# Kernel tuning notes

Hardware: AMD Instinct MI355X
Metric: run time of the kernel (lower is better)

## Reference

```python
import math
import jax, jax.numpy as jnp
from jax import lax

D_MODEL = 1024
BATCH = 16
SEQ = 256
DEPTH = 2
DEC_BATCH = 2
DEC_SEQ = 2048
PAST_LEN = 256

GRID_W = 64
N_MIXERS = 2
N_ATTN_LAYERS = (DEPTH + 1) // 2
N_SSM_LAYERS = DEPTH // 2
N_HEADS = 16
N_KV_HEADS = 4
HEAD_DIM = D_MODEL // N_HEADS
Q_PER_KV = N_HEADS // N_KV_HEADS
QKV_DIM = (N_HEADS + 2 * N_KV_HEADS) * HEAD_DIM
WINDOW = 128
BLOCK = 128
ATTN_SCALE = HEAD_DIM ** -0.5
ROPE_BASE = 10000.0
GROUP_CH = 16
N_GROUPS = D_MODEL // GROUP_CH
STATE_DIM = 64
D_FF = 4 * D_MODEL
N_MOD = 6
RMS_EPS = 1e-6
NEG_INF = -1e30


def _rmsnorm(x, g):
    x32 = x.astype(jnp.float32)
    y = x32 * lax.rsqrt(jnp.mean(x32 * x32, axis=-1, keepdims=True) + RMS_EPS)
    return (y * g.astype(jnp.float32)).astype(x.dtype)


def _modulation(cvec, w_mod, b_mod):
    return jnp.split(jax.nn.silu(cvec) @ w_mod + b_mod, N_MOD, axis=-1)


def _modulate(x, g, shift, scale):
    return _rmsnorm(x, g) * (1 + scale) + shift


def _mlp(h, w1, w2):
    a = jax.nn.relu(h @ w1)
    return (a * a) @ w2


def _split_qkv(qkv):
    b, l = qkv.shape[:2]
    q = qkv[..., :N_HEADS * HEAD_DIM].reshape(b, l, N_HEADS, HEAD_DIM)
    k = qkv[..., N_HEADS * HEAD_DIM:(N_HEADS + N_KV_HEADS) * HEAD_DIM].reshape(b, l, N_KV_HEADS, HEAD_DIM)
    v = qkv[..., (N_HEADS + N_KV_HEADS) * HEAD_DIM:].reshape(b, l, N_KV_HEADS, HEAD_DIM)
    return q, k, v


def _grid_positions(n_tokens):
    rows = n_tokens // GRID_W
    row = jnp.repeat(jnp.arange(rows, dtype=jnp.float32), GRID_W)
    col = jnp.tile(jnp.arange(GRID_W, dtype=jnp.float32), rows)
    return row, col


def _rotate(x, ang):
    cos = jnp.cos(ang)[None, :, None, :].astype(x.dtype)
    sin = jnp.sin(ang)[None, :, None, :].astype(x.dtype)
    x1, x2 = jnp.split(x, 2, axis=-1)
    return jnp.concatenate([x1 * cos - x2 * sin, x1 * sin + x2 * cos], axis=-1)


def _axial_rope(x, row, col):
    n_freq = HEAD_DIM // 4
    freqs = ROPE_BASE ** (-jnp.arange(n_freq, dtype=jnp.float32) / n_freq)
    half = HEAD_DIM // 2
    return jnp.concatenate([_rotate(x[..., :half], row[:, None] * freqs),
                            _rotate(x[..., half:], col[:, None] * freqs)], axis=-1)


def _sink_column(sink, lead_shape):
    s = sink.astype(jnp.float32).reshape((1,) * (len(lead_shape) - 3) + (N_KV_HEADS, Q_PER_KV, 1, 1))
    return jnp.broadcast_to(s, lead_shape + (1,))


def _context_attention(q, k, v, sink):
    b, l = q.shape[:2]
    nb = l // BLOCK
    qb = q.reshape(b, nb, BLOCK, N_KV_HEADS, Q_PER_KV, HEAD_DIM).transpose(1, 0, 2, 3, 4, 5)

    def one_block(q_blk):
        s = jnp.einsum('bqkgd,bckd->bkgqc', q_blk, k).astype(jnp.float32) * ATTN_SCALE
        logits = jnp.concatenate([s, _sink_column(sink, s.shape[:-1])], axis=-1)
        p = jax.nn.softmax(logits, axis=-1)[..., :-1].astype(v.dtype)
        o = jnp.einsum('bkgqc,bckd->bqkgd', p, v)
        return o.reshape(b, BLOCK, N_HEADS * HEAD_DIM)

    out = lax.map(one_block, qb)
    return out.transpose(1, 0, 2, 3).reshape(b, l, N_HEADS * HEAD_DIM)


def _latent_window_attention(q, k, v, k_ctx, v_ctx, sink):
    b, l = q.shape[:2]
    nb = l // BLOCK
    lc = k_ctx.shape[1]
    pad = ((0, 0), (BLOCK, BLOCK), (0, 0), (0, 0))
    kp = jnp.pad(k, pad).reshape(b, nb + 2, BLOCK, N_KV_HEADS, HEAD_DIM)
    vp = jnp.pad(v, pad).reshape(b, nb + 2, BLOCK, N_KV_HEADS, HEAD_DIM)
    kw = jnp.concatenate([kp[:, :-2], kp[:, 1:-1], kp[:, 2:]], axis=2)
    vw = jnp.concatenate([vp[:, :-2], vp[:, 1:-1], vp[:, 2:]], axis=2)
    qb = q.reshape(b, nb, BLOCK, N_KV_HEADS, Q_PER_KV, HEAD_DIM)
    s_win = jnp.einsum('bnqkgd,bnskd->bnkgqs', qb, kw).astype(jnp.float32) * ATTN_SCALE
    s_ctx = jnp.einsum('bnqkgd,bckd->bnkgqc', qb, k_ctx).astype(jnp.float32) * ATTN_SCALE
    r = jnp.arange(BLOCK)[:, None]
    j = jnp.arange(3 * BLOCK)[None, :]
    band = jnp.abs(j - BLOCK - r) <= WINDOW
    kpos = jnp.arange(nb)[:, None] * BLOCK - BLOCK + jnp.arange(3 * BLOCK)[None, :]
    valid = (kpos >= 0) & (kpos < l)
    mask = (band[None, :, :] & valid[:, None, :])[None, :, None, None]
    logits = jnp.concatenate([jnp.where(mask, s_win, NEG_INF), s_ctx,
                              _sink_column(sink, s_ctx.shape[:-1])], axis=-1)
    p = jax.nn.softmax(logits, axis=-1)
    p_win = p[..., :3 * BLOCK].astype(v.dtype)
    p_ctx = p[..., 3 * BLOCK:3 * BLOCK + lc].astype(v.dtype)
    o = (jnp.einsum('bnkgqs,bnskd->bnqkgd', p_win, vw)
         + jnp.einsum('bnkgqc,bckd->bnqkgd', p_ctx, v_ctx))
    return o.reshape(b, l, N_HEADS * HEAD_DIM)


def _complex_affine_combine(left, right):
    ar1, ai1, br1, bi1 = left
    ar2, ai2, br2, bi2 = right
    return (ar1 * ar2 - ai1 * ai2,
            ar1 * ai2 + ai1 * ar2,
            ar2 * br1 - ai2 * bi1 + br2,
            ar2 * bi1 + ai2 * br1 + bi2)


def _ssm_scan(u, lam_re, lam_im, log_dt, b_re, b_im, s0_re, s0_im, reverse):
    lam_re = lam_re.astype(jnp.float32)
    lam_im = lam_im.astype(jnp.float32)
    dt = jnp.exp(log_dt.astype(jnp.float32))[:, None]
    mag = jnp.exp(lam_re * dt)
    ang = lam_im * dt
    ab_re = mag * jnp.cos(ang)
    ab_im = mag * jnp.sin(ang)
    den = lam_re * lam_re + lam_im * lam_im
    num_re = ab_re - 1.0
    num_im = ab_im
    f_re = (num_re * lam_re + num_im * lam_im) / den
    f_im = (num_im * lam_re - num_re * lam_im) / den
    b_re = b_re.astype(jnp.float32)
    b_im = b_im.astype(jnp.float32)
    bb_re = f_re[..., None] * b_re - f_im[..., None] * b_im
    bb_im = f_re[..., None] * b_im + f_im[..., None] * b_re
    bu_re = jnp.einsum('blgc,gpc->blgp', u, bb_re)
    bu_im = jnp.einsum('blgc,gpc->blgp', u, bb_im)
    if reverse:
        bu_re = jnp.flip(bu_re, axis=1)
        bu_im = jnp.flip(bu_im, axis=1)
    s0_re = s0_re.astype(jnp.float32)
    s0_im = s0_im.astype(jnp.float32)
    first_re = ab_re * s0_re - ab_im * s0_im + bu_re[:, 0]
    first_im = ab_re * s0_im + ab_im * s0_re + bu_im[:, 0]
    bu_re = bu_re.at[:, 0].set(first_re)
    bu_im = bu_im.at[:, 0].set(first_im)
    a_re = jnp.broadcast_to(ab_re, bu_re.shape)
    a_im = jnp.broadcast_to(ab_im, bu_im.shape)
    _, _, s_re, s_im = lax.associative_scan(_complex_affine_combine, (a_re, a_im, bu_re, bu_im), axis=1)
    if reverse:
        s_re = jnp.flip(s_re, axis=1)
        s_im = jnp.flip(s_im, axis=1)
    return s_re, s_im


def _bidir_s5(h, s0, lam_re, lam_im, log_dt, b_re, b_im, c_re, c_im, d_skip, w_a, w_b):
    b, l, _ = h.shape
    u = h.astype(jnp.float32).reshape(b, l, N_GROUPS, GROUP_CH)
    y = u * d_skip.astype(jnp.float32).reshape(N_GROUPS, GROUP_CH)
    states = []
    for d in range(2):
        s_re, s_im = _ssm_scan(u, lam_re[d], lam_im[d], log_dt[d], b_re[d], b_im[d],
                               s0[:, d, 0], s0[:, d, 1], reverse=(d == 1))
        y = (y + jnp.einsum('blgp,gcp->blgc', s_re, c_re[d].astype(jnp.float32))
             - jnp.einsum('blgp,gcp->blgc', s_im, c_im[d].astype(jnp.float32)))
        states.append((s_re, s_im))
    y = jax.nn.gelu(y.reshape(b, l, D_MODEL).astype(h.dtype))
    return (y @ w_a) * jax.nn.sigmoid(y @ w_b), states


def setup_inputs(seed: int = 0) -> dict:
    key = jax.random.key(seed)
    ks = jax.random.split(key, 27)

    def nrm(k, shape, scale=1.0):
        return jax.random.normal(k, shape, jnp.float32) * scale

    lam_n = jnp.arange(STATE_DIM, dtype=jnp.float32)
    lam_re = -0.5 + nrm(ks[14], (N_SSM_LAYERS, 2, N_GROUPS, STATE_DIM), 0.01)
    lam_im = math.pi * lam_n + nrm(ks[15], (N_SSM_LAYERS, 2, N_GROUPS, STATE_DIM), 0.01)
    log_dt = jax.random.uniform(ks[16], (N_SSM_LAYERS, 2, N_GROUPS), jnp.float32,
                                math.log(1e-3), math.log(1e-1))
    return {
        "x_prompt": nrm(ks[0], (BATCH, SEQ, D_MODEL)),
        "x_sample": nrm(ks[1], (DEC_BATCH, DEC_SEQ, D_MODEL)),
        "cache_k": nrm(ks[2], (DEC_BATCH, N_ATTN_LAYERS, PAST_LEN, N_KV_HEADS, HEAD_DIM)),
        "cache_v": nrm(ks[3], (DEC_BATCH, N_ATTN_LAYERS, PAST_LEN, N_KV_HEADS, HEAD_DIM)),
        "state_ssm": nrm(ks[4], (DEC_BATCH, N_SSM_LAYERS, 2, 2, N_GROUPS, STATE_DIM), 0.1),
        "c": nrm(ks[5], (DEC_BATCH, D_MODEL)),
        "c_ctx": nrm(ks[6], (D_MODEL,)),
        "norm1_g": 1.0 + nrm(ks[7], (DEPTH, D_MODEL), 0.01),
        "norm2_g": 1.0 + nrm(ks[8], (DEPTH, D_MODEL), 0.01),
        "w_mod": nrm(ks[9], (DEPTH, D_MODEL, N_MOD * D_MODEL), 0.5 * D_MODEL ** -0.5),
        "b_mod": nrm(ks[10], (DEPTH, N_MOD * D_MODEL), 0.01),
        "w_qkv": nrm(ks[11], (N_ATTN_LAYERS, D_MODEL, QKV_DIM), D_MODEL ** -0.5),
        "w_o": nrm(ks[12], (N_ATTN_LAYERS, N_HEADS * HEAD_DIM, D_MODEL), (N_HEADS * HEAD_DIM) ** -0.5),
        "attn_sink": nrm(ks[13], (N_ATTN_LAYERS, N_HEADS), 0.5),
        "ssm_lam_re": lam_re,
        "ssm_lam_im": lam_im,
        "ssm_log_dt": log_dt,
        "ssm_b_re": nrm(ks[17], (N_SSM_LAYERS, 2, N_GROUPS, STATE_DIM, GROUP_CH), (2 * GROUP_CH) ** -0.5),
        "ssm_b_im": nrm(ks[18], (N_SSM_LAYERS, 2, N_GROUPS, STATE_DIM, GROUP_CH), (2 * GROUP_CH) ** -0.5),
        "ssm_c_re": nrm(ks[19], (N_SSM_LAYERS, 2, N_GROUPS, GROUP_CH, STATE_DIM), STATE_DIM ** -0.5),
        "ssm_c_im": nrm(ks[20], (N_SSM_LAYERS, 2, N_GROUPS, GROUP_CH, STATE_DIM), STATE_DIM ** -0.5),
        "ssm_d": nrm(ks[21], (N_SSM_LAYERS, D_MODEL)),
        "glu_w_a": nrm(ks[22], (N_SSM_LAYERS, D_MODEL, D_MODEL), D_MODEL ** -0.5),
        "glu_w_b": nrm(ks[23], (N_SSM_LAYERS, D_MODEL, D_MODEL), D_MODEL ** -0.5),
        "mlp_w1": nrm(ks[24], (DEPTH, D_MODEL, D_FF), D_MODEL ** -0.5),
        "mlp_w2": nrm(ks[25], (DEPTH, D_FF, D_MODEL), D_FF ** -0.5),
        "final_norm_g": 1.0 + nrm(ks[26], (D_MODEL,), 0.01),
    }


def reference(x_prompt, x_sample, cache_k, cache_v, state_ssm, c, c_ctx,
              norm1_g, norm2_g, w_mod, b_mod, w_qkv, w_o, attn_sink,
              ssm_lam_re, ssm_lam_im, ssm_log_dt, ssm_b_re, ssm_b_im, ssm_c_re, ssm_c_im,
              ssm_d, glu_w_a, glu_w_b, mlp_w1, mlp_w2, final_norm_g):
    xp = x_prompt
    xx = x_sample
    bp = xp.shape[0]
    row, col = _grid_positions(xx.shape[1])
    new_k, new_v, new_s = [], [], []
# ... rest of the reference not shown
```

## Files before the change

kernel.hip:

```cpp
#include <hip/hip_runtime.h>
#include <hip/hip_cooperative_groups.h>
#include <cstdio>
#include <cstdint>
namespace cg = cooperative_groups;

#define LAS __attribute__((address_space(3)))
typedef unsigned short bf16_t;
typedef short bf16x8 __attribute__((ext_vector_type(8)));
typedef float f32x4 __attribute__((ext_vector_type(4)));
typedef float f32x16 __attribute__((ext_vector_type(16)));
typedef float f32x2 __attribute__((ext_vector_type(2)));
typedef unsigned u32x4 __attribute__((ext_vector_type(4)));
typedef unsigned u32x2 __attribute__((ext_vector_type(2)));
typedef __bf16 bf16x2v __attribute__((ext_vector_type(2)));
#define DI __device__ __forceinline__

DI unsigned pk2(float a, float b) { f32x2 v = {a, b}; bf16x2v r = __builtin_convertvector(v, bf16x2v); return __builtin_bit_cast(unsigned, r); }
DI float bf2f(unsigned short u) { return __builtin_bit_cast(float, (unsigned)u << 16); }
DI float wave_sum(float v) {
#pragma unroll
    for (int o = 1; o < 64; o <<= 1) v += __shfl_xor(v, o);
    return v;
}

// ... 261 lines not shown
            for (int w = 0; w < 8; ++w) s += red[(w * 3 + v) * 64 + cc];
            ((float*)(ws + WS_MOD))[(l * 3 + v) * 6144 + n0 + cc] = s; }
    }
    {
        LAS float* scr = (LAS float*)(lds + 32768 + wid * 8704);
        const int gw = bid * 8 + wid, NGW = G * 8;
        constexpr int I_QKV = 16 * 48, I_O = 16 * 32, I_G = 16 * 32, I_1 = 16 * 128, I_2 = 64 * 32;
        constexpr int NIT = I_QKV + I_O + 2 * I_G + 2 * I_1 + 2 * I_2;
        for (int it = gw; it < NIT; it += NGW) {
            int r = it;
            if (r < I_QKV) { transpose_mat(P.in[11], 1024, 1536, (bf16_t*)(ws + WS_WQKV), r, scr, lane, 0); continue; } r -= I_QKV;
            if (r < I_O) { transpose_mat(P.in[12], 1024, 1024, (bf16_t*)(ws + WS_WO), r, scr, lane, 0); continue; } r -= I_O;
            if (r < I_G) { transpose_mat(P.in[22], 1024, 1024, (bf16_t*)(ws + WS_WGLU), r, scr, lane, 1); continue; } r -= I_G;
            if (r < I_G) { transpose_mat(P.in[23], 1024, 1024, (bf16_t*)(ws + WS_WGLU), r, scr, lane, 2); continue; } r -= I_G;
            if (r < 2 * I_1) { const int l = r / I_1; transpose_mat(P.in[24] + (size_t)l * D * FF, 1024, 4096, (bf16_t*)(ws + WS_W1) + (size_t)l * D * FF, r % I_1, scr, lane, 0); continue; } r -= 2 * I_1;
            { const int l = r / I_2; transpose_mat(P.in[25] + (size_t)l * D * FF, 4096, 1024, (bf16_t*)(ws + WS_W2) + (size_t)l * D * FF, r % I_2, scr, lane, 0); }
        }
    }
    const int gt = bid * 512 + tid, NGT = G * 512;
    for (int e = gt; e < 2 * 256 * 256; e += NGT) {
        const int tok = e >> 8, c = e & 255;
        ((bf16_t*)(ws + WS_KB))[(size_t)(T + tok) * 256 + c] = (bf16_t)(pk2(P.in[2][e], 0.f) & 0xffffu);
    }
    for (int e = gt; e < 2 * 256 * 256; e += NGT) {
        const int c = e >> 9, tok = e & 511;
        ((bf16_t*)(ws + WS_VT))[(size_t)c * KROWS + T + tok] = (bf16_t)(pk2(P.in[3][tok * 256 + c], 0.f) & 0xffffu);
    }
    for (int e = gt; e < 2048 * 32; e += NGT) {
        const int tp = e >> 5, k = e & 31, f = k & 15; const float pos = (k >> 4) ? (float)(tp & 63) : (float)(tp >> 6);
        const float freq = powf(10000.f, -(float)f / 16.f); const float ang = pos * freq;
        ((float*)(ws + WS_ROPE))[e] = cosf(ang); ((float*)(ws + WS_ROPE))[2048 * 32 + e] = sinf(ang);
    }
    for (int e = gt; e < 2 * 64 * 64; e += NGT) {
        const int dg = e >> 6, p = e & 63;
        const float dt = expf(P.in[16][dg]), lre = P.in[14][e], lim = P.in[15][e];
        const float mag = expf(lre * dt), ang = lim * dt; const float are = mag * cosf(ang), aim = mag * sinf(ang);
        const float den = lre * lre + lim * lim, nre = are - 1.f, nim = aim;
        const float fre = (nre * lre + nim * lim) / den, fim = (nim * lre - nre * lim) / den;
        ((float*)(ws + WS_ABAR))[e * 2] = are; ((float*)(ws + WS_ABAR))[e * 2 + 1] = aim;
        bf16_t* bbm = (bf16_t*)(ws + WS_BBM) + (size_t)dg * 128 * 16; bf16_t* ccm = (bf16_t*)(ws + WS_CCM) + (size_t)dg * 16 * 128;
        for (int c = 0; c < 16; ++c) {
            const float br = P.in[17][(size_t)e * 16 + c], bi = P.in[18][(size_t)e * 16 + c];
            bbm[p * 16 + c] = (bf16_t)(pk2(fre * br - fim * bi, 0.f) & 0xffffu);
            bbm[(64 + p) * 16 + c] = (bf16_t)(pk2(fre * bi + fim * br, 0.f) & 0xffffu);
            const float cr = P.in[19][((size_t)dg * 16 + c) * 64 + p], ci = P.in[20][((size_t)dg * 16 + c) * 64 + p];
            const int k = 4 * (p & 31) + 2 * (p >> 5);
            ccm[c * 128 + k] = (bf16_t)(pk2(cr, 0.f) & 0xffffu); ccm[c * 128 + k + 1] = (bf16_t)(pk2(-ci, 0.f) & 0xffffu);
        }
    }
}

template <int MODE>
DI void norm_phase(const Params& P, const float* gain, const float* modl, int sh_off, int sc_off) {
    const int tid = threadIdx.x, wid = tid >> 6, lane = tid & 63;
    float* X = (float*)(P.ws + WS_X); const float* P1 = (const float*)(P.ws + WS_P1); bf16_t* HB = (bf16_t*)(P.ws + WS_HB);
    for (int row = blockIdx.x * 8 + wid; row < T; row += gridDim.x * 8) {
        const float* src = (MODE == 0) ? (row < TCTX ? P.in[0] + (size_t)row * D : P.in[1] + (size_t)(row - TCTX) * D) : X + (size_t)row * D;
        f32x4 v[4]; float ss = 0.f;
#pragma unroll
        for (int j = 0; j < 4; ++j) { v[j] = *(const f32x4*)(src + 4 * lane + 256 * j);
            if (MODE >= 2) { v[j] += *(const f32x4*)(P1 + (size_t)row * D + 4 * lane + 256 * j); if (MODE == 2) *(f32x4*)(X + (size_t)row * D + 4 * lane + 256 * j) = v[j]; }
            ss += (v[j][0] * v[j][0] + v[j][1] * v[j][1]) + (v[j][2] * v[j][2] + v[j][3] * v[j][3]); }
        const float rinv = rsqrtf(wave_sum(ss) * (1.f / D) + 1e-6f);
        if (MODE == 3) {
#pragma unroll
            for (int j = 0; j < 4; ++j) { const f32x4 g = *(const f32x4*)(gain + 4 * lane + 256 * j); *(f32x4*)(P.out + (size_t)row * D + 4 * lane + 256 * j) = v[j] * rinv * g; }
        } else {
            const int vec = row < TCTX ? 0 : (row < TCTX + LLAT ? 1 : 2); const float* mv = modl + vec * 6144;
#pragma unroll
            for (int j = 0; j < 4; ++j) { const int c = 4 * lane + 256 * j; const f32x4 g = *(const f32x4*)(gain + c), sc = *(const f32x4*)(mv + sc_off + c), sh = *(const f32x4*)(mv + sh_off + c);
                const f32x4 h = (v[j] * rinv * g) * (sc + 1.f) + sh; u32x2 w; w.x = pk2(h[0], h[1]); w.y = pk2(h[2], h[3]); *(u32x2*)(HB + (size_t)row * D + c) = w; }
        }
    }
}

DI void attn_phase(const Params& P, LAS unsigned char* lds) {
    const int tid = threadIdx.x, wid = tid >> 6, lane = tid & 63, r = lane & 15, g4 = lane >> 4;
    const bf16_t* QB = (const bf16_t*)(P.ws + WS_QB); const bf16_t* KB = (const bf16_t*)(P.ws + WS_KB); const bf16_t* VT = (const bf16_t*)(P.ws + WS_VT); bf16_t* OB = (bf16_t*)(P.ws + WS_OB);
    const float LOG2E = 1.44269504089f, SC = 0.125f * 1.44269504089f;
    const int lrow = tid >> 3, lch = tid & 7;
    for (int u = blockIdx.x; u < 1024; u += gridDim.x) {
        int h, tok0, win0, nwin, ctx0, ipos0; bool lat;
        if (u < 512) { const int b = u >> 5; h = (u >> 1) & 15; const int n = u & 1; tok0 = 256 * b + 128 * n; win0 = 0; nwin = 0; ctx0 = 256 * b; lat = false; ipos0 = 0; }
        else { const int v = u - 512, b = v >> 8; h = (v >> 4) & 15; const int n = v & 15; const int tb = TCTX + LLAT * b; tok0 = tb + 128 * n;
            const int j0 = (128 * n - 128) < 0 ? 0 : (128 * n - 128), j1 = (128 * n + 256) > LLAT ? LLAT : (128 * n + 256);
            win0 = tb + j0; nwin = (j1 - j0) >> 6; ctx0 = T + 256 * b; lat = true; ipos0 = 128 * n - j0; }
        const int kvh = h >> 2, ntile = nwin + 4;
        const bf16_t* qp = QB + (size_t)(tok0 + 16 * wid + r) * D + h * 64 + 8 * g4;
        const bf16x8 qb0 = *(const bf16x8*)qp, qb1 = *(const bf16x8*)(qp + 32);
        float m_run = P.in[13][h] * LOG2E, l_run = (g4 == 0) ? 1.f : 0.f;
        f32x4 o[4];
#pragma unroll
        for (int dt = 0; dt < 4; ++dt) o[dt] = (f32x4){0.f, 0.f, 0.f, 0.f};
        const int iq = ipos0 + 16 * wid + r;
        u32x4 kreg, vreg;
        { const int tk = (0 < nwin) ? win0 : ctx0;
          kreg = *(const u32x4*)(KB + (size_t)(tk + lrow) * 256 + kvh * 64 + lch * 8); vreg = *(const u32x4*)(VT + (size_t)(kvh * 64 + lrow) * KROWS + tk + lch * 8); }
        *(LAS u32x4*)(lds + lrow * 144 + lch * 16) = kreg; *(LAS u32x4*)(lds + 9216 + lrow * 144 + lch * 16) = vreg;
        __syncthreads();
        for (int t = 0; t < ntile; ++t) {
            LAS unsigned char* Kb = lds + (t & 1) * 18432; LAS unsigned char* Vb = Kb + 9216;
            if (t + 1 < ntile) { const int tk = (t + 1 < nwin) ? win0 + 64 * (t + 1) : ctx0 + 64 * (t + 1 - nwin);
                kreg = *(const u32x4*)(KB + (size_t)(tk + lrow) * 256 + kvh * 64 + lch * 8); vreg = *(const u32x4*)(VT + (size_t)(kvh * 64 + lrow) * KROWS + tk + lch * 8); }
            f32x4 s[4];
#pragma unroll
            for (int kt = 0; kt < 4; ++kt) {
                const bf16x8 a0 = *(const LAS bf16x8*)(Kb + (16 * kt + r) * 144 + g4 * 16), a1 = *(const LAS bf16x8*)(Kb + (16 * kt + r) * 144 + 64 + g4 * 16);
                f32x4 z = {0.f, 0.f, 0.f, 0.f};
                z = __builtin_amdgcn_mfma_f32_16x16x32_bf16(a0, qb0, z, 0, 0, 0);
                s[kt] = __builtin_amdgcn_mfma_f32_16x16x32_bf16(a1, qb1, z, 0, 0, 0);
            }
            const bool masked = lat && (t < nwin);
            float mx = -3.0e38f;
#pragma unroll
            for (int kt = 0; kt < 4; ++kt)
#pragma unroll
                for (int i = 0; i < 4; ++i) { float x = s[kt][i] * SC;
                    if (masked) { const int dj = 64 * t + 16 * kt + 4 * g4 + i - iq; if (dj > 128 || dj < -128) x = -1.0e30f; }
                    s[kt][i] = x; mx = fmaxf(mx, x); }
            mx = fmaxf(mx, __shfl_xor(mx, 16)); mx = fmaxf(mx, __shfl_xor(mx, 32));
            const float mnew = fmaxf(m_run, mx), alpha = exp2f(m_run - mnew); m_run = mnew;
            float ls = 0.f;
#pragma unroll
            for (int kt = 0; kt < 4; ++kt)
#pragma unroll
                for (int i = 0; i < 4; ++i) { const float p = exp2f(s[kt][i] - mnew); s[kt][i] = p; ls += p; }
            l_run = l_run * alpha + ls;
#pragma unroll
            for (int dt = 0; dt < 4; ++dt) o[dt] *= alpha;
            u32x4 pw01, pw23;
            pw01.x = pk2(s[0][0], s[0][1]); pw01.y = pk2(s[0][2], s[0][3]); pw01.z = pk2(s[1][0], s[1][1]); pw01.w = pk2(s[1][2], s[1][3]);
            pw23.x = pk2(s[2][0], s[2][1]); pw23.y = pk2(s[2][2], s[2][3]); pw23.z = pk2(s[3][0], s[3][1]); pw23.w = pk2(s[3][2], s[3][3]);
            const bf16x8 pb01 = __builtin_bit_cast(bf16x8, pw01), pb23 = __builtin_bit_cast(bf16x8, pw23);
#pragma unroll
            for (int dt = 0; dt < 4; ++dt) {
                const LAS unsigned char* vr = Vb + (16 * dt + r) * 144 + g4 * 8;
                u32x4 va; const u32x2 l0 = *(const LAS u32x2*)(vr), h0 = *(const LAS u32x2*)(vr + 32), l1 = *(const LAS u32x2*)(vr + 64), h1 = *(const LAS u32x2*)(vr + 96);
                va.x = l0.x; va.y = l0.y; va.z = h0.x; va.w = h0.y;
                o[dt] = __builtin_amdgcn_mfma_f32_16x16x32_bf16(__builtin_bit_cast(bf16x8, va), pb01, o[dt], 0, 0, 0);
                va.x = l1.x; va.y = l1.y; va.z = h1.x; va.w = h1.y;
                o[dt] = __builtin_amdgcn_mfma_f32_16x16x32_bf16(__builtin_bit_cast(bf16x8, va), pb23, o[dt], 0, 0, 0);
            }
            if (t + 1 < ntile) { LAS unsigned char* Kn = lds + ((t + 1) & 1) * 18432; *(LAS u32x4*)(Kn + lrow * 144 + lch * 16) = kreg; *(LAS u32x4*)(Kn + 9216 + lrow * 144 + lch * 16) = vreg; }
            __syncthreads();
        }
        float l = l_run; l += __shfl_xor(l, 16); l += __shfl_xor(l, 32);
        const float inv = 1.f / l;
        bf16_t* op = OB + (size_t)(tok0 + 16 * wid + r) * D + h * 64 + 4 * g4;
#pragma unroll
        for (int dt = 0; dt < 4; ++dt) { u32x2 w; w.x = pk2(o[dt][0] * inv, o[dt][1] * inv); w.y = pk2(o[dt][2] * inv, o[dt][3] * inv); *(u32x2*)(op + 16 * dt) = w; }
    }
}

DI void ssm_phase(const Params& P, LAS unsigned char* lds) {
    const int tid = threadIdx.x, wid = tid >> 6, lane = tid & 63, p = lane & 31, h = lane >> 5;
    const int gw = wid * gridDim.x + blockIdx.x;
    int g, dir, tokX, tokY, nsteps; bool lat;
    if (gw < 128) { g = gw >> 1; dir = gw & 1; tokX = TCTX; tokY = TCTX + LLAT; nsteps = LLAT; lat = true; }
    else if (gw < 1152) { const int id = gw - 128; const int pr = id >> 7; g = (id >> 1) & 63; dir = id & 1; tokX = 512 * pr; tokY = 512 * pr + 256; nsteps = 256; lat = false; }
    else return;
    LAS unsigned char* S = lds + wid * 8704;
    const bf16_t* HB = (const bf16_t*)(P.ws + WS_HB);
    float* YP = (float*)(P.ws + WS_YP) + (size_t)dir * T * D;
    const int dg = dir * 64 + g;
    const float* ab = (const float*)(P.ws + WS_ABAR) + (size_t)dg * 128;
    const float ar0 = ab[2 * p], ai0 = ab[2 * p + 1], ar1 = ab[2 * (p + 32)], ai1 = ab[2 * (p + 32) + 1];
    bf16x8 bbq[4], ccb[4];
#pragma unroll
    for (int q = 0; q < 4; ++q) bbq[q] = *(const bf16x8*)((const bf16_t*)(P.ws + WS_BBM) + ((size_t)dg * 128 + q * 32 + p) * 16 + 8 * h);
#pragma unroll
    for (int ks = 0; ks < 4; ++ks) ccb[ks] = *(const bf16x8*)((const bf16_t*)(P.ws + WS_CCM) + ((size_t)dg * 16 + (lane & 15)) * 128 + 32 * ks + 8 * (lane >> 4));
    float sr0 = 0.f, si0 = 0.f, sr1 = 0.f, si1 = 0.f;
    if (lat) { const float* s0 = P.in[4] + ((size_t)(h * 2 + dir) * 2) * 4096 + g * 64;
        sr0 = s0[p]; sr1 = s0[p + 32]; si0 = s0[4096 + p]; si1 = s0[4096 + p + 32]; }
    const int hh = (p >> 2) & 1, ii = 4 * (p >> 3) + (p & 3);
    const bf16_t* ubase = HB + (size_t)((hh ? tokY : tokX) + ii) * D + 16 * g + 8 * h;
    const int ntile = nsteps >> 4;
    const int c16 = lane & 15, g4 = lane >> 4;
    bf16x8 a_nxt = *(const bf16x8*)(ubase + (size_t)(dir ? nsteps - 16 : 0) * D);
    for (int tt = 0; tt < ntile; ++tt) {
        const int t0 = dir ? nsteps - 16 - 16 * tt : 16 * tt;
        const bf16x8 a = a_nxt;
        if (tt + 1 < ntile) a_nxt = *(const bf16x8*)(ubase + (size_t)(dir ? t0 - 16 : t0 + 16) * D);
        f32x16 acc[4];
#pragma unroll
        for (int q = 0; q < 4; ++q) { f32x16 z;
#pragma unroll
            for (int i = 0; i < 16; ++i) z[i] = 0.f;
            acc[q] = __builtin_amdgcn_mfma_f32_32x32x16_bf16(a, bbq[q], z, 0, 0, 0); }
#define SSM_STEP(i) { const float nr0 = ar0 * sr0 - ai0 * si0 + acc[0][i], ni0 = ar0 * si0 + ai0 * sr0 + acc[2][i]; \
                      const float nr1 = ar1 * sr1 - ai1 * si1 + acc[1][i], ni1 = ar1 * si1 + ai1 * sr1 + acc[3][i]; \
                      sr0 = nr0; si0 = ni0; sr1 = nr1; si1 = ni1; u32x2 w; w.x = pk2(nr0, ni0); w.y = pk2(nr1, ni1); *(LAS u32x2*)(S + (16 * h + (i)) * 272 + p * 8) = w; }
        if (dir == 0) {
#pragma unroll
            for (int i = 0; i < 16; ++i) SSM_STEP(i)
        } else {
#pragma unroll
            for (int i = 15; i >= 0; --i) SSM_STEP(i)
        }
#undef SSM_STEP
        asm volatile("" ::: "memory");
#pragma unroll
        for (int mt = 0; mt < 2; ++mt) {
            f32x4 y = {0.f, 0.f, 0.f, 0.f};
#pragma unroll
            for (int ks = 0; ks < 4; ++ks) { const bf16x8 sa = *(const LAS bf16x8*)(S + (16 * mt + c16) * 272 + 64 * ks + 16 * g4);
                y = __builtin_amdgcn_mfma_f32_16x16x32_bf16(sa, ccb[ks], y, 0, 0, 0); }
            float* yp = YP + (size_t)((mt ? tokY : tokX) + t0 + 4 * g4) * D + 16 * g + c16;
#pragma unroll
            for (int i = 0; i < 4; ++i) yp[(size_t)i * D] = y[i];
        }
        asm volatile("" ::: "memory");
    }
    if (!lat) { float* so = P.out + OUT_S + ((size_t)((tokX >> 8) + h) * 2 + dir) * 2 * 4096 + g * 64;
        so[p] = sr0; so[p + 32] = sr1; so[4096 + p] = si0; so[4096 + p + 32] = si1; }
}

DI void combine_phase(const Params& P) {
    const bf16_t* HB = (const bf16_t*)(P.ws + WS_HB); const float* Y0 = (const float*)(P.ws + WS_YP); const float* Y1 = Y0 + (size_t)T * D; bf16_t* YB = (bf16_t*)(P.ws + WS_QB);
    const float* dsk = P.in[21];
    for (size_t e = ((size_t)blockIdx.x * 512 + threadIdx.x) * 8; e < (size_t)T * D; e += (size_t)gridDim.x * 512 * 8) {
        const int c = (int)(e & 1023);
        const u32x4 ub = *(const u32x4*)(HB + e);
        const f32x4 a0 = *(const f32x4*)(Y0 + e), a1 = *(const f32x4*)(Y0 + e + 4), b0 = *(const f32x4*)(Y1 + e), b1 = *(const f32x4*)(Y1 + e + 4), d0 = *(const f32x4*)(dsk + c), d1 = *(const f32x4*)(dsk + c + 4);
        f32x4 u0, u1;
        u0[0] = __builtin_bit_cast(float, ub.x << 16); u0[1] = __builtin_bit_cast(float, ub.x & 0xffff0000u); u0[2] = __builtin_bit_cast(float, ub.y << 16); u0[3] = __builtin_bit_cast(float, ub.y & 0xffff0000u);
        u1[0] = __builtin_bit_cast(float, ub.z << 16); u1[1] = __builtin_bit_cast(float, ub.z & 0xffff0000u); u1[2] = __builtin_bit_cast(float, ub.w << 16); u1[3] = __builtin_bit_cast(float, ub.w & 0xffff0000u);
        const f32x4 v0 = d0 * u0 + a0 + b0, v1 = d1 * u1 + a1 + b1;
        float v[8] = {v0[0], v0[1], v0[2], v0[3], v1[0], v1[1], v1[2], v1[3]};
#pragma unroll
        for (int j = 0; j < 8; ++j) { const float x = v[j]; const float z = 1.5957691216f * (x + 0.044715f * x * x * x); v[j] = x / (1.f + __expf(-z)); }
        u32x4 w; w.x = pk2(v[0], v[1]); w.y = pk2(v[2], v[3]); w.z = pk2(v[4], v[5]); w.w = pk2(v[6], v[7]);
        *(u32x4*)(YB + e) = w;
    }
}


#define XB_TMO      128
#define XB_XCNT(j)  (256  + 64 * (j))
#define XB_XSUB(j)  (1280 + 64 * (j))
#define XB_XGEN(j)  (2304 + 64 * (j))
#define XB_TOP      3328
#define XB_TOPGEN   3392
#define XCD_BAR_WORDS 3456
#define XB_SPIN_CAP (1u << 18)
DI unsigned xb_ld(unsigned* p)              { return __hip_atomic_load(p, __ATOMIC_RELAXED, __HIP_MEMORY_SCOPE_AGENT); }
DI unsigned xb_add(unsigned* p, unsigned v) { return __hip_atomic_fetch_add(p, v, __ATOMIC_RELAXED, __HIP_MEMORY_SCOPE_AGENT); }
DI unsigned xb_xcc_id() { return (unsigned)__builtin_amdgcn_s_getreg((3 << 11) | 20) & 0xFu; }
#define XB_SPIN(cond, bar) do { unsigned _sp = 0; while (cond) { __builtin_amdgcn_s_sleep(1); \
    if ((++_sp & 255u) == 0u) { if (xb_ld(&(bar)[XB_TMO])) break; if (_sp > XB_SPIN_CAP) { atomicAdd(&(bar)[XB_TMO], 1u); break; } } } } while (0)
struct XcdBarrier { unsigned* bar; unsigned x; volatile LAS unsigned* st; };
DI XcdBarrier xcd_barrier_post(unsigned* bar, volatile LAS unsigned* st) {
    XcdBarrier b; b.bar = bar; b.x = xb_xcc_id(); b.st = st;
    if (threadIdx.x == 0) (void)xb_add(&bar[XB_XCNT(b.x)], 1u);
    return b;
}
DI void xcd_barrier_complete(unsigned* bar, unsigned x, unsigned& nloc, unsigned& nx) {
    const unsigned G = gridDim.x * gridDim.y * gridDim.z;
    unsigned sum, cnt, mine, sp = 0u;
    for (;;) {
        sum = 0u; cnt = 0u; mine = 0u;
#pragma unroll
        for (unsigned j = 0; j < 16; ++j) { const unsigned c = xb_ld(&bar[XB_XCNT(j)]); sum += c; cnt += (c > 0u) ? 1u : 0u; mine = (j == x) ? c : mine; }
        if (sum == G) break;
        __builtin_amdgcn_s_sleep(1);
        if ((++sp & 255u) == 0u) { if (xb_ld(&bar[XB_TMO])) break; if (sp > XB_SPIN_CAP) { atomicAdd(&bar[XB_TMO], 1u); break; } }
    }
    nloc = mine > 0u ? mine : 1u; nx = cnt > 0u ? cnt : 1u;
}
DI void xcd_barrier(const XcdBarrier& b) {
    asm volatile("s_waitcnt vmcnt(0)" ::: "memory");
    __syncthreads();
    if (threadIdx.x == 0) {
        unsigned* bar = b.bar;
        __builtin_amdgcn_s_waitcnt(0);
        unsigned nloc = b.st[0], nx = b.st[1];
        if (nloc == 0u) { xcd_barrier_complete(bar, b.x, nloc, nx); b.st[0] = nloc; b.st[1] = nx; }
        const unsigned old = xb_add(&bar[XB_XSUB(b.x)], 1u);
        const unsigned gen = old / nloc;
        if (old + 1u == (gen + 1u) * nloc) {
            __builtin_amdgcn_fence(__ATOMIC_RELEASE, "agent");
            asm volatile("s_waitcnt vmcnt(0)" ::: "memory");
            const unsigned og = xb_add(&bar[XB_TOP], 1u);
            const unsigned tg = og / nx;
            if (og + 1u == (tg + 1u) * nx) xb_add(&bar[XB_TOPGEN], 1u);
            else XB_SPIN(xb_ld(&bar[XB_TOPGEN]) == tg, bar);
            __builtin_amdgcn_fence(__ATOMIC_ACQUIRE, "agent");
            xb_add(&bar[XB_XGEN(b.x)], 1u);
            asm volatile("s_waitcnt vmcnt(0)" ::: "memory");
        } else {
            XB_SPIN(xb_ld(&bar[XB_XGEN(b.x)]) == gen, bar);
            __builtin_amdgcn_fence(__ATOMIC_ACQUIRE, "agent");
            asm volatile("s_waitcnt vmcnt(0)" ::: "memory");
        }
    }
    __syncthreads();
}

constexpr int NPHASE = 16;
#ifndef REPMASK
#define REPMASK 0
#endif
#ifndef EXTRA_SYNCS
#define EXTRA_SYNCS 0
#endif
constexpr int LDS_BYTES = 147456;
__global__ void __launch_bounds__(512, 2) fwd_kernel(Params P) {
    extern __shared__ __attribute__((aligned(16))) unsigned char lds_raw[];
    LAS unsigned char* lds = (LAS unsigned char*)lds_raw;
    cg::grid_group grid = cg::this_grid();
    unsigned char* ws = P.ws;
    const float* MOD = (const float*)(ws + WS_MOD);
    const int lo = P.ph_lo, hi = P.ph_hi, G = gridDim.x;
    volatile LAS unsigned* MISC = (volatile LAS unsigned*)(lds + 131072);
    if (threadIdx.x < 64) MISC[threadIdx.x] = 0u;
    __syncthreads();
    XcdBarrier bar = xcd_barrier_post((unsigned*)ws, MISC + 8);
#define IN(k) (lo <= (k) && (k) < hi)
#define SYNC(k) do { if (IN(k) && IN((k) + 1)) { if ((k) == 0) grid.sync(); else xcd_barrier(bar); } } while (0)
#define PHASE(k, ...) do { if (IN(k)) { __VA_ARGS__; if ((REPMASK >> (k)) & 1) { xcd_barrier(bar); __VA_ARGS__; } } SYNC(k); } while (0)
#define GEMM_QKV { pg8::Gemm g{(const bf16_t*)(ws + WS_HB), (const bf16_t*)(ws + WS_WQKV), D, D}; pg8::StaticOrder S; S.init(T, NQKV, 1, G, blockIdx.x); \
        pg8::EpiQkv E{(bf16_t*)(ws + WS_QB), (bf16_t*)(ws + WS_KB), (bf16_t*)(ws + WS_VT), P.out + OUT_K, P.out + OUT_V, (const float*)(ws + WS_ROPE), (const float*)(ws + WS_ROPE) + 2048 * 32}; \
        pg8::gemm_phase(lds, g, S, E); }
#define GEMM_WO { pg8::Gemm g{(const bf16_t*)(ws + WS_OB), (const bf16_t*)(ws + WS_WO), D, D / 2}; pg8::StaticOrder S; S.init(T, D, 2, G, blockIdx.x); \
        pg8::EpiResid E{P.in[0], P.in[1] - (size_t)TCTX * D, (float*)(ws + WS_X), (float*)(ws + WS_P1), MOD + 2048}; \
        pg8::gemm_phase(lds, g, S, E); }
#define GEMM_MLP1(l) { pg8::Gemm g{(const bf16_t*)(ws + WS_HB), (const bf16_t*)(ws + WS_W1) + (size_t)(l) * D * FF, D, D}; pg8::StaticOrder S; S.init(T, FF, 1, G, blockIdx.x); \
        pg8::EpiRelu2 E{(bf16_t*)(ws + WS_AB), FF}; pg8::gemm_phase(lds, g, S, E); }
#define GEMM_MLP2(l) { pg8::Gemm g{(const bf16_t*)(ws + WS_AB), (const bf16_t*)(ws + WS_W2) + (size_t)(l) * D * FF, FF, FF / 2}; pg8::StaticOrder S; S.init(T, D, 2, G, blockIdx.x); \
        pg8::EpiResid E{(const float*)(ws + WS_X), (const float*)(ws + WS_X), (float*)(ws + WS_X), (float*)(ws + WS_P1), MOD + (l) * 3 * 6144 + 5120}; \
        pg8::gemm_phase(lds, g, S, E); }
#define GEMM_GLU { pg8::Gemm g{(const bf16_t*)(ws + WS_QB), (const bf16_t*)(ws + WS_WGLU), D, D}; pg8::StaticOrder S; S.init(T, 2 * D, 1, G, blockIdx.x); \
        pg8::EpiGlu E{(float*)(ws + WS_X), MOD + 3 * 6144 + 2048}; pg8::gemm_phase(lds, g, S, E); }
    PHASE(0, prep_phase(P, lds));
    for (int x = 0; x < EXTRA_SYNCS; ++x) xcd_barrier(bar);
    PHASE(1, norm_phase<0>(P, P.in[7], MOD, 0, 1024));
    PHASE(2, GEMM_QKV);
    PHASE(3, attn_phase(P, lds));
    PHASE(4, GEMM_WO);
    PHASE(5, norm_phase<2>(P, P.in[8], MOD, 3072, 4096));
    PHASE(6, GEMM_MLP1(0));
    PHASE(7, GEMM_MLP2(0));
    PHASE(8, norm_phase<2>(P, P.in[7] + D, MOD + 3 * 6144, 0, 1024));
    PHASE(9, ssm_phase(P, lds));
    PHASE(10, combine_phase(P));
    PHASE(11, GEMM_GLU);
    PHASE(12, norm_phase<1>(P, P.in[8] + D, MOD + 3 * 6144, 3072, 4096));
    PHASE(13, GEMM_MLP1(1));
    PHASE(14, GEMM_MLP2(1));
    PHASE(15, norm_phase<3>(P, P.in[26], MOD, 0, 0));
#undef IN
}

#ifndef MK_MULTI
#define MK_MULTI 0
#endif
extern "C" void kernel_launch(void* const* d_in, const int* in_sizes, int n_in, void* d_out, int out_size, void* d_ws, size_t ws_size, hipStream_t stream) {
    static int grid = 0;
    if (grid == 0) {
        int dev = 0, cus = 0, per_cu = 0;
        hipGetDevice(&dev);
        hipDeviceGetAttribute(&cus, hipDeviceAttributeMultiprocessorCount, dev);
        hipFuncSetAttribute((const void*)fwd_kernel, hipFuncAttributeMaxDynamicSharedMemorySize, LDS_BYTES);
        hipOccupancyMaxActiveBlocksPerMultiprocessor(&per_cu, (const void*)fwd_kernel, 512, LDS_BYTES);
        if (per_cu < 1) { fprintf(stderr, "occupancy query gave %d\n", per_cu); per_cu = 1; }
        if (per_cu > 1) per_cu = 1;
        grid = cus * per_cu;
        if (grid > 256) grid = 256;
    }
    (void)hipMemsetAsync(d_ws, 0, 16384, stream);
    Params p{};
    for (int i = 0; i < 27; ++i) p.in[i] = (const float*)d_in[i];
    p.out = (float*)d_out; p.ws = (unsigned char*)d_ws;
#if MK_MULTI
    for (int k = 0; k < NPHASE; ++k) { p.ph_lo = k; p.ph_hi = k + 1; hipLaunchKernelGGL(fwd_kernel, dim3(grid), dim3(512), LDS_BYTES, stream, p); }
#else
    p.ph_lo = 0; p.ph_hi = NPHASE;
    void* args[] = {&p};
    hipError_t e = hipLaunchCooperativeKernel((const void*)fwd_kernel, dim3(grid), dim3(512), args, LDS_BYTES, stream);
    if (e != hipSuccess) fprintf(stderr, "cooperative launch failed: %s (grid %d)\n", hipGetErrorString(e), grid);
#endif
}
```

Measured before the change: 797.2 us.

## Chunk the S5 scan into parallel 128-token segments with a carry pass

Replaces the sequential per-group/direction S5 scan, which walks up to 2048 steps per wave, with a two-pass chunked scan. Pass 1 computes each 128-token chunk's end state from zero. Pass 3 combines earlier chunk states using A^128, obtained by repeated squaring, then rescans its chunk. The D-skip and GELU combine is fused into the backward pass's epilogue, which drops the separate combine phase and the fp32 Y buffers. The cost is redundant scan work, a new workspace buffer for chunk states, and a short serial carry loop. The phase-0 grid.sync also moves to a path that only runs when hi < 0, so the default phase 0 to 1 sync now uses the XCD barrier.

Measured after the change: 721.1 us. 9.6% less time.

```diff
diff --git a/kernel.hip b/kernel.hip
--- a/kernel.hip
+++ b/kernel.hip
@@ -437,89 +437,148 @@
     }
 }
 
-DI void ssm_phase(const Params& P, LAS unsigned char* lds) {
+constexpr size_t WS_E = 232 * MiB;
+struct SsmItem { int g, k, nchunk, seqX, tokX, tokY; bool lat; };
+DI SsmItem ssm_item(int gw) {
+    SsmItem it; it.g = gw & 63; const int pi = gw >> 6;
+    if (pi < 16) { const int sp = pi >> 1; it.k = pi & 1; it.nchunk = 2; it.seqX = 2 * sp; it.tokX = 512 * sp + 128 * it.k; it.tokY = it.tokX + 256; it.lat = false; }
+    else { it.k = pi - 16; it.nchunk = 16; it.seqX = 16; it.tokX = TCTX + 128 * it.k; it.tokY = it.tokX + LLAT; it.lat = true; }
+    return it;
+}
+DI size_t ssm_eidx(int dir, int seq, int chunk, int g) { return ((((size_t)dir * 18 + seq) * 16 + chunk) * 64 + g) * 128; }
+
+#define SSM_SCAN_STEP(i, WRITE_S) { const float nr0 = ar0 * sr0 - ai0 * si0 + acc[0][i], ni0 = ar0 * si0 + ai0 * sr0 + acc[2][i]; \
+        const float nr1 = ar1 * sr1 - ai1 * si1 + acc[1][i], ni1 = ar1 * si1 + ai1 * sr1 + acc[3][i]; \
+        sr0 = nr0; si0 = ni0; sr1 = nr1; si1 = ni1; \
+        if (WRITE_S) { u32x2 w; w.x = pk2(nr0, ni0); w.y = pk2(nr1, ni1); *(LAS u32x2*)(S + (16 * h + (i)) * 272 + p * 8) = w; } }
+
+DI void ssm_pass1(const Params& P) {
     const int tid = threadIdx.x, wid = tid >> 6, lane = tid & 63, p = lane & 31, h = lane >> 5;
     const int gw = wid * gridDim.x + blockIdx.x;
-    int g, dir, tokX, tokY, nsteps; bool lat;
-    if (gw < 128) { g = gw >> 1; dir = gw & 1; tokX = TCTX; tokY = TCTX + LLAT; nsteps = LLAT; lat = true; }
-    else if (gw < 1152) { const int id = gw - 128; const int pr = id >> 7; g = (id >> 1) & 63; dir = id & 1; tokX = 512 * pr; tokY = 512 * pr + 256; nsteps = 256; lat = false; }
-    else return;
-    LAS unsigned char* S = lds + wid * 8704;
+    if (gw >= 2048) return;
+    const SsmItem it = ssm_item(gw);
     const bf16_t* HB = (const bf16_t*)(P.ws + WS_HB);
-    float* YP = (float*)(P.ws + WS_YP) + (size_t)dir * T * D;
-    const int dg = dir * 64 + g;
+    float* E = (float*)(P.ws + WS_E);
+    const int hh = (p >> 2) & 1, ii = 4 * (p >> 3) + (p & 3);
+    const bf16_t* ubase = HB + (size_t)((hh ? it.tokY : it.tokX) + ii) * D + 16 * it.g + 8 * h;
+    bf16x8 a[8];
+#pragma unroll
+    for (int t = 0; t < 8; ++t) a[t] = *(const bf16x8*)(ubase + (size_t)(16 * t) * D);
+    LAS unsigned char* S = nullptr;
+#pragma unroll
+    for (int dir = 0; dir < 2; ++dir) {
+        const int dg = dir * 64 + it.g;
+        const float* ab = (const float*)(P.ws + WS_ABAR) + (size_t)dg * 128;
+        const float ar0 = ab[2 * p], ai0 = ab[2 * p + 1], ar1 = ab[2 * (p + 32)], ai1 = ab[2 * (p + 32) + 1];
+        bf16x8 bbq[4];
+#pragma unroll
+        for (int q = 0; q < 4; ++q) bbq[q] = *(const bf16x8*)((const bf16_t*)(P.ws + WS_BBM) + ((size_t)dg * 128 + q * 32 + p) * 16 + 8 * h);
+        float sr0 = 0.f, si0 = 0.f, sr1 = 0.f, si1 = 0.f;
+#pragma unroll
+        for (int tt = 0; tt < 8; ++tt) {
+            const int ti = dir ? 7 - tt : tt;
+            f32x16 acc[4];
+#pragma unroll
+            for (int q = 0; q < 4; ++q) { f32x16 z;
+#pragma unroll
+                for (int i = 0; i < 16; ++i) z[i] = 0.f;
+                acc[q] = __builtin_amdgcn_mfma_f32_32x32x16_bf16(a[ti], bbq[q], z, 0, 0, 0); }
+            if (dir == 0) {
+#pragma unroll
+                for (int i = 0; i < 16; ++i) SSM_SCAN_STEP(i, false)
+            } else {
+#pragma unroll
+                for (int i = 15; i >= 0; --i) SSM_SCAN_STEP(i, false)
+            }
+        }
+        float* e = E + ssm_eidx(dir, it.seqX + h, it.k, it.g);
+        e[p] = sr0; e[p + 32] = sr1; e[64 + p] = si0; e[64 + p + 32] = si1;
+    }
+}
+
+template <int DIR>
+DI void ssm_dir(const Params& P, const SsmItem& it, LAS unsigned char* S, const bf16x8 (&a)[8], f32x4 (&yacc)[8][2], int lane) {
+    const int p = lane & 31, h = lane >> 5, c16 = lane & 15, g4 = lane >> 4;
+    const int dg = DIR * 64 + it.g;
     const float* ab = (const float*)(P.ws + WS_ABAR) + (size_t)dg * 128;
     const float ar0 = ab[2 * p], ai0 = ab[2 * p + 1], ar1 = ab[2 * (p + 32)], ai1 = ab[2 * (p + 32) + 1];
     bf16x8 bbq[4], ccb[4];
 #pragma unroll
     for (int q = 0; q < 4; ++q) bbq[q] = *(const bf16x8*)((const bf16_t*)(P.ws + WS_BBM) + ((size_t)dg * 128 + q * 32 + p) * 16 + 8 * h);
 #pragma unroll
-    for (int ks = 0; ks < 4; ++ks) ccb[ks] = *(const bf16x8*)((const bf16_t*)(P.ws + WS_CCM) + ((size_t)dg * 16 + (lane & 15)) * 128 + 32 * ks + 8 * (lane >> 4));
+    for (int ks = 0; ks < 4; ++ks) ccb[ks] = *(const bf16x8*)((const bf16_t*)(P.ws + WS_CCM) + ((size_t)dg * 16 + c16) * 128 + 32 * ks + 8 * g4);
+    float pr0 = ar0, pi0 = ai0, pr1 = ar1, pi1 = ai1;
+#pragma unroll
+    for (int q = 0; q < 7; ++q) { const float t0 = pr0 * pr0 - pi0 * pi0, t1 = 2.f * pr0 * pi0, t2 = pr1 * pr1 - pi1 * pi1, t3 = 2.f * pr1 * pi1; pr0 = t0; pi0 = t1; pr1 = t2; pi1 = t3; }
     float sr0 = 0.f, si0 = 0.f, sr1 = 0.f, si1 = 0.f;
-    if (lat) { const float* s0 = P.in[4] + ((size_t)(h * 2 + dir) * 2) * 4096 + g * 64;
-        sr0 = s0[p]; sr1 = s0[p + 32]; si0 = s0[4096 + p]; si1 = s0[4096 + p + 32]; }
-    const int hh = (p >> 2) & 1, ii = 4 * (p >> 3) + (p & 3);
-    const bf16_t* ubase = HB + (size_t)((hh ? tokY : tokX) + ii) * D + 16 * g + 8 * h;
-    const int ntile = nsteps >> 4;
-    const int c16 = lane & 15, g4 = lane >> 4;
-    bf16x8 a_nxt = *(const bf16x8*)(ubase + (size_t)(dir ? nsteps - 16 : 0) * D);
-    for (int tt = 0; tt < ntile; ++tt) {
-        const int t0 = dir ? nsteps - 16 - 16 * tt : 16 * tt;
-        const bf16x8 a = a_nxt;
-        if (tt + 1 < ntile) a_nxt = *(const bf16x8*)(ubase + (size_t)(dir ? t0 - 16 : t0 + 16) * D);
+    const int seq = it.seqX + h;
+    if (it.lat) { const float* s0 = P.in[4] + ((size_t)(h * 2 + DIR) * 2) * 4096 + it.g * 64; sr0 = s0[p]; sr1 = s0[p + 32]; si0 = s0[4096 + p]; si1 = s0[4096 + p + 32]; }
+    const float* E = (const float*)(P.ws + WS_E);
+    const int nj = DIR ? (it.nchunk - 1 - it.k) : it.k;
+    for (int jj = 0; jj < nj; ++jj) {
+        const int j = DIR ? (it.nchunk - 1 - jj) : jj;
+        const float* e = E + ssm_eidx(DIR, seq, j, it.g);
+        const float er0 = e[p], er1 = e[p + 32], ei0 = e[64 + p], ei1 = e[64 + p + 32];
+        const float n0 = pr0 * sr0 - pi0 * si0 + er0, m0 = pr0 * si0 + pi0 * sr0 + ei0, n1 = pr1 * sr1 - pi1 * si1 + er1, m1 = pr1 * si1 + pi1 * sr1 + ei1;
+        sr0 = n0; si0 = m0; sr1 = n1; si1 = m1;
+    }
+    bf16_t* YB = (bf16_t*)(P.ws + WS_QB); const bf16_t* HB = (const bf16_t*)(P.ws + WS_HB);
+    const float dsk = P.in[21][16 * it.g + c16];
+#pragma unroll
+    for (int tt = 0; tt < 8; ++tt) {
+        const int ti = DIR ? 7 - tt : tt;
         f32x16 acc[4];
 #pragma unroll
         for (int q = 0; q < 4; ++q) { f32x16 z;
 #pragma unroll
             for (int i = 0; i < 16; ++i) z[i] = 0.f;
-            acc[q] = __builtin_amdgcn_mfma_f32_32x32x16_bf16(a, bbq[q], z, 0, 0, 0); }
-#define SSM_STEP(i) { const float nr0 = ar0 * sr0 - ai0 * si0 + acc[0][i], ni0 = ar0 * si0 + ai0 * sr0 + acc[2][i]; \
-                      const float nr1 = ar1 * sr1 - ai1 * si1 + acc[1][i], ni1 = ar1 * si1 + ai1 * sr1 + acc[3][i]; \
-                      sr0 = nr0; si0 = ni0; sr1 = nr1; si1 = ni1; u32x2 w; w.x = pk2(nr0, ni0); w.y = pk2(nr1, ni1); *(LAS u32x2*)(S + (16 * h + (i)) * 272 + p * 8) = w; }
-        if (dir == 0) {
-#pragma unroll
-            for (int i = 0; i < 16; ++i) SSM_STEP(i)
+            acc[q] = __builtin_amdgcn_mfma_f32_32x32x16_bf16(a[ti], bbq[q], z, 0, 0, 0); }
+        if (DIR == 0) {
+#pragma unroll
+            for (int i = 0; i < 16; ++i) SSM_SCAN_STEP(i, true)
         } else {
 #pragma unroll
-            for (int i = 15; i >= 0; --i) SSM_STEP(i)
-        }
-#undef SSM_STEP
+            for (int i = 15; i >= 0; --i) SSM_SCAN_STEP(i, true)
+        }
         asm volatile("" ::: "memory");
 #pragma unroll
         for (int mt = 0; mt < 2; ++mt) {
-            f32x4 y = {0.f, 0.f, 0.f, 0.f};
+            f32x4 y = DIR ? yacc[ti][mt] : (f32x4){0.f, 0.f, 0.f, 0.f};
 #pragma unroll
             for (int ks = 0; ks < 4; ++ks) { const bf16x8 sa = *(const LAS bf16x8*)(S + (16 * mt + c16) * 272 + 64 * ks + 16 * g4);
                 y = __builtin_amdgcn_mfma_f32_16x16x32_bf16(sa, ccb[ks], y, 0, 0, 0); }
-            float* yp = YP + (size_t)((mt ? tokY : tokX) + t0 + 4 * g4) * D + 16 * g + c16;
-#pragma unroll
-            for (int i = 0; i < 4; ++i) yp[(size_t)i * D] = y[i];
+            if (DIR == 0) yacc[ti][mt] = y;
+            else {
+                const size_t base = (size_t)((mt ? it.tokY : it.tokX) + 16 * ti + 4 * g4) * D + 16 * it.g + c16;
+#pragma unroll
+                for (int i = 0; i < 4; ++i) { const float x = y[i] + dsk * bf2f(HB[base + (size_t)i * D]); const float z = 1.5957691216f * (x + 0.044715f * x * x * x);
+                    YB[base + (size_t)i * D] = (bf16_t)(pk2(x / (1.f + __expf(-z)), 0.f) & 0xffffu); }
+            }
         }
         asm volatile("" ::: "memory");
     }
-    if (!lat) { float* so = P.out + OUT_S + ((size_t)((tokX >> 8) + h) * 2 + dir) * 2 * 4096 + g * 64;
+    if (!it.lat && ((DIR == 0 && it.k == it.nchunk - 1) || (DIR == 1 && it.k == 0))) {
+        float* so = P.out + OUT_S + ((size_t)seq * 2 + DIR) * 2 * 4096 + it.g * 64;
         so[p] = sr0; so[p + 32] = sr1; so[4096 + p] = si0; so[4096 + p + 32] = si1; }
 }
 
-DI void combine_phase(const Params& P) {
-    const bf16_t* HB = (const bf16_t*)(P.ws + WS_HB); const float* Y0 = (const float*)(P.ws + WS_YP); const float* Y1 = Y0 + (size_t)T * D; bf16_t* YB = (bf16_t*)(P.ws + WS_QB);
-    const float* dsk = P.in[21];
-    for (size_t e = ((size_t)blockIdx.x * 512 + threadIdx.x) * 8; e < (size_t)T * D; e += (size_t)gridDim.x * 512 * 8) {
-        const int c = (int)(e & 1023);
-        const u32x4 ub = *(const u32x4*)(HB + e);
-        const f32x4 a0 = *(const f32x4*)(Y0 + e), a1 = *(const f32x4*)(Y0 + e + 4), b0 = *(const f32x4*)(Y1 + e), b1 = *(const f32x4*)(Y1 + e + 4), d0 = *(const f32x4*)(dsk + c), d1 = *(const f32x4*)(dsk + c + 4);
-        f32x4 u0, u1;
-        u0[0] = __builtin_bit_cast(float, ub.x << 16); u0[1] = __builtin_bit_cast(float, ub.x & 0xffff0000u); u0[2] = __builtin_bit_cast(float, ub.y << 16); u0[3] = __builtin_bit_cast(float, ub.y & 0xffff0000u);
-        u1[0] = __builtin_bit_cast(float, ub.z << 16); u1[1] = __builtin_bit_cast(float, ub.z & 0xffff0000u); u1[2] = __builtin_bit_cast(float, ub.w << 16); u1[3] = __builtin_bit_cast(float, ub.w & 0xffff0000u);
-        const f32x4 v0 = d0 * u0 + a0 + b0, v1 = d1 * u1 + a1 + b1;
-        float v[8] = {v0[0], v0[1], v0[2], v0[3], v1[0], v1[1], v1[2], v1[3]};
-#pragma unroll
-        for (int j = 0; j < 8; ++j) { const float x = v[j]; const float z = 1.5957691216f * (x + 0.044715f * x * x * x); v[j] = x / (1.f + __expf(-z)); }
-        u32x4 w; w.x = pk2(v[0], v[1]); w.y = pk2(v[2], v[3]); w.z = pk2(v[4], v[5]); w.w = pk2(v[6], v[7]);
-        *(u32x4*)(YB + e) = w;
-    }
-}
-
+DI void ssm_pass3(const Params& P, LAS unsigned char* lds) {
+    const int tid = threadIdx.x, wid = tid >> 6, lane = tid & 63, p = lane & 31, h = lane >> 5;
+    const int gw = wid * gridDim.x + blockIdx.x;
+    if (gw >= 2048) return;
+    const SsmItem it = ssm_item(gw);
+    LAS unsigned char* S = lds + wid * 8704;
+    const bf16_t* HB = (const bf16_t*)(P.ws + WS_HB);
+    const int hh = (p >> 2) & 1, ii = 4 * (p >> 3) + (p & 3);
+    const bf16_t* ubase = HB + (size_t)((hh ? it.tokY : it.tokX) + ii) * D + 16 * it.g + 8 * h;
+    bf16x8 a[8];
+#pragma unroll
+    for (int t = 0; t < 8; ++t) a[t] = *(const bf16x8*)(ubase + (size_t)(16 * t) * D);
+    f32x4 yacc[8][2];
+    ssm_dir<0>(P, it, S, a, yacc, lane);
+    ssm_dir<1>(P, it, S, a, yacc, lane);
+}
+#undef SSM_SCAN_STEP
 
 #define XB_TMO      128
 #define XB_XCNT(j)  (256  + 64 * (j))
@@ -601,8 +660,9 @@
     if (threadIdx.x < 64) MISC[threadIdx.x] = 0u;
     __syncthreads();
     XcdBarrier bar = xcd_barrier_post((unsigned*)ws, MISC + 8);
+    if (hi < 0) grid.sync();
 #define IN(k) (lo <= (k) && (k) < hi)
-#define SYNC(k) do { if (IN(k) && IN((k) + 1)) { if ((k) == 0) grid.sync(); else xcd_barrier(bar); } } while (0)
+#define SYNC(k) do { if (IN(k) && IN((k) + 1)) { xcd_barrier(bar); } } while (0)
 #define PHASE(k, ...) do { if (IN(k)) { __VA_ARGS__; if ((REPMASK >> (k)) & 1) { xcd_barrier(bar); __VA_ARGS__; } } SYNC(k); } while (0)
 #define GEMM_QKV { pg8::Gemm g{(const bf16_t*)(ws + WS_HB), (const bf16_t*)(ws + WS_WQKV), D, D}; pg8::StaticOrder S; S.init(T, NQKV, 1, G, blockIdx.x); \
         pg8::EpiQkv E{(bf16_t*)(ws + WS_QB), (bf16_t*)(ws + WS_KB), (bf16_t*)(ws + WS_VT), P.out + OUT_K, P.out + OUT_V, (const float*)(ws + WS_ROPE), (const float*)(ws + WS_ROPE) + 2048 * 32}; \
@@ -627,8 +687,8 @@
     PHASE(6, GEMM_MLP1(0));
     PHASE(7, GEMM_MLP2(0));
     PHASE(8, norm_phase<2>(P, P.in[7] + D, MOD + 3 * 6144, 0, 1024));
-    PHASE(9, ssm_phase(P, lds));
-    PHASE(10, combine_phase(P));
+    PHASE(9, ssm_pass1(P));
+    PHASE(10, ssm_pass3(P, lds));
     PHASE(11, GEMM_GLU);
     PHASE(12, norm_phase<1>(P, P.in[8] + D, MOD + 3 * 6144, 3072, 4096));
     PHASE(13, GEMM_MLP1(1));
```
